# Kernel optimization log

Measured on AMD Instinct MI355X. Metric: run time of the kernel, lower is better.

Reference implementation:

```python
import math
import jax, jax.numpy as jnp
from jax import lax
import numpy as np

D_MODEL = 2048
BATCH = 8
SEQ = 2048
DEPTH = 2

HEAD_DIM = 64
BLOCK_Q = 128
EPS = 1e-6
NEG = -1e30
BIG = 1e4
N_BUCKETS = 32
MAX_DISTANCE = 128
A_HEADS = 16
A_KV_HEADS = 2
A_WINDOW = 128
B_HEADS = 16
B_KV_GROUPS = 2
CMP_BLOCK = 32
CMP_STRIDE = 16
CMP_HIDDEN = 256
SLC_BLOCK = 64
SLC_TOPK = 8
B_WINDOW = 512
N_GATES = 3
BIAS_HEADS = A_HEADS + B_HEADS
A_Q = A_HEADS * HEAD_DIM
A_KV = A_KV_HEADS * HEAD_DIM
B_Q = B_HEADS * HEAD_DIM
B_KV = B_KV_GROUPS * HEAD_DIM
EVEN_SPLITS = [A_Q, A_KV, A_KV, B_Q, B_KV, B_KV, B_KV, B_KV, B_KV, B_KV, B_HEADS * N_GATES]
EVEN_IN = sum(EVEN_SPLITS)
EVEN_OUT = A_Q + B_Q
C_HEADS = 16
Q_LORA = 768
KV_LORA = 512
NOPE_DIM = 128
ROPE_DIM = 64
V_DIM = 128
ROPE_THETA = 10000.0
ODD_IN = Q_LORA + KV_LORA + ROPE_DIM
ODD_OUT = C_HEADS * V_DIM
D_FF = 4 * D_MODEL


def rmsnorm(x, g):
    xf = x.astype(jnp.float32)
    y = xf * lax.rsqrt(jnp.mean(xf * xf, axis=-1, keepdims=True) + EPS)
    return (y * g.astype(jnp.float32)).astype(x.dtype)


def t5_bucket(dist):
    dist = jnp.maximum(dist, 0)
    max_exact = N_BUCKETS // 2
    d = jnp.maximum(dist, 1).astype(jnp.float32)
    large = max_exact + (jnp.log(d / max_exact) / math.log(MAX_DISTANCE / max_exact)
                         * (N_BUCKETS - max_exact)).astype(jnp.int32)
    large = jnp.minimum(large, N_BUCKETS - 1)
    return jnp.where(dist < max_exact, dist, large)


def softmax_f32(logits):
    return jax.nn.softmax(logits.astype(jnp.float32), axis=-1)


def band_keys(k, n_prev):
    b, s, g, d = k.shape
    nb = s // BLOCK_Q
    kb = k.reshape(b, nb, BLOCK_Q, g, d)
    kp = jnp.pad(kb, ((0, 0), (n_prev, 0), (0, 0), (0, 0), (0, 0)))
    return jnp.concatenate([kp[:, j:j + nb] for j in range(n_prev + 1)], axis=2)


def banded_gqa(q, k, v, window, bias_table, sinks=None):
    b, s, h, d = q.shape
    g = k.shape[2]
    hpg = h // g
    nb = s // BLOCK_Q
    n_prev = (window - 1 + BLOCK_Q - 1) // BLOCK_Q
    kl = (n_prev + 1) * BLOCK_Q
    kb = band_keys(k, n_prev)
    vb = band_keys(v, n_prev)
    qb = q.reshape(b, nb, BLOCK_Q, g, hpg, d)
    logits = jnp.einsum('bnqgjd,bnkgd->bngjqk', qb, kb).astype(jnp.float32) * (d ** -0.5)
    qpos = jnp.arange(nb)[:, None] * BLOCK_Q + jnp.arange(BLOCK_Q)[None]
    kpos = (jnp.arange(nb)[:, None] - n_prev) * BLOCK_Q + jnp.arange(kl)[None]
    dist = qpos[:, :, None] - kpos[:, None, :]
    valid = (dist >= 0) & (dist < window) & (kpos[:, None, :] >= 0)
    bias = bias_table[t5_bucket(dist)].astype(jnp.float32)
    bias = bias.reshape(nb, BLOCK_Q, kl, g, hpg).transpose(0, 3, 4, 1, 2)
    logits = jnp.where(valid[:, None, None], logits + bias, NEG)
    if sinks is not None:
        sink = sinks.astype(jnp.float32).reshape(g, hpg)[None, None, :, :, None, None]
        sink = jnp.broadcast_to(sink, logits.shape[:-1] + (1,))
        p = softmax_f32(jnp.concatenate([logits, sink], axis=-1))[..., :-1]
    else:
        p = softmax_f32(logits)
    out = jnp.einsum('bngjqk,bnkgd->bnqgjd', p.astype(v.dtype), vb)
    return out.reshape(b, s, h, d)


def compress_blocks(k, pos_emb, w1, w2):
    b, s, g, d = k.shape
    nc = (s - CMP_BLOCK) // CMP_STRIDE + 1
    idx = jnp.arange(nc)[:, None] * CMP_STRIDE + jnp.arange(CMP_BLOCK)[None]
    blocks = k[:, idx] + pos_emb[:, None, :]
    blocks = blocks.transpose(0, 1, 3, 2, 4).reshape(b, nc, g, CMP_BLOCK * d)
    return jax.nn.gelu(blocks @ w1) @ w2


def nsa_attention(q, kc_raw, vc_raw, ks, vs, kw, vw, gates, bias_table,
                  cmp_pos_k, cmp_pos_v, cmp_k_w1, cmp_k_w2, cmp_v_w1, cmp_v_w2):
    b, s, h, d = q.shape
    g = kc_raw.shape[2]
    hpg = h // g
    scale = d ** -0.5
    tpos = jnp.arange(s)
    kc = compress_blocks(kc_raw, cmp_pos_k, cmp_k_w1, cmp_k_w2)
    vc = compress_blocks(vc_raw, cmp_pos_v, cmp_v_w1, cmp_v_w2)
    nc = kc.shape[1]
    qg = q.reshape(b, s, g, hpg, d)
    logits = jnp.einsum('bsgjd,bcgd->bgjsc', qg, kc).astype(jnp.float32) * scale
    cend = jnp.arange(nc) * CMP_STRIDE + CMP_BLOCK - 1
    cdist = tpos[:, None] - cend[None, :]
    cbias = bias_table[t5_bucket(cdist)].astype(jnp.float32)
    cbias = cbias.reshape(s, nc, g, hpg).transpose(2, 3, 0, 1)
    logits = jnp.where(cdist >= 0, logits + cbias, NEG)
    any_visible = (tpos >= CMP_BLOCK - 1).astype(jnp.float32)[:, None]
    p_cmp = softmax_f32(logits) * any_visible
    o_cmp = jnp.einsum('bgjsc,bcgd->bsgjd', p_cmp.astype(vc.dtype), vc).reshape(b, s, h, d)
    ns = s // SLC_BLOCK
    c_start = np.arange(nc) * CMP_STRIDE
    s_start = np.arange(ns) * SLC_BLOCK
    overlap = ((c_start[:, None] <= s_start[None] + SLC_BLOCK - 1) &
               (c_start[:, None] + CMP_BLOCK - 1 >= s_start[None])).astype(np.float32)
    p_slc = jnp.einsum('bgsc,cn->bgsn', p_cmp.sum(axis=2), jnp.asarray(overlap))
    blk = jnp.arange(ns)[None, :]
    cur = tpos[:, None] // SLC_BLOCK
    forced = (blk == 0) | (blk == cur) | (blk == cur - 1)
    future = blk * SLC_BLOCK > tpos[:, None]
    score = jnp.where(future, NEG, jnp.where(forced, BIG, p_slc))
    k_eff = min(SLC_TOPK, ns)
    _, sel = lax.top_k(score, k_eff)
    kblk = ks.reshape(b, ns, SLC_BLOCK, g, d).transpose(0, 3, 1, 2, 4)
    vblk = vs.reshape(b, ns, SLC_BLOCK, g, d).transpose(0, 3, 1, 2, 4)
    bi = jnp.arange(b)[:, None, None, None]
    gi = jnp.arange(g)[None, :, None, None]
    table_g = bias_table.reshape(N_BUCKETS, g, hpg)
    nb = s // BLOCK_Q

    def slc_chunk(args):
        qc, selc, qpos = args
        kg = kblk[bi, gi, selc]
        vg = vblk[bi, gi, selc]
        lg = jnp.einsum('bqgjd,bgqkld->bgjqkl', qc, kg).astype(jnp.float32) * scale
        kpos = selc[..., None] * SLC_BLOCK + jnp.arange(SLC_BLOCK)
        dist = qpos[None, None, :, None, None] - kpos
        bias = table_g[t5_bucket(dist), gi[..., None]].astype(jnp.float32)
        bias = bias.transpose(0, 1, 5, 2, 3, 4)
        lg = jnp.where((dist >= 0)[:, :, None], lg + bias, NEG)
        shp = lg.shape
        p = softmax_f32(lg.reshape(shp[:4] + (shp[4] * shp[5],))).reshape(shp)
        return jnp.einsum('bgjqkl,bgqkld->bqgjd', p.astype(vg.dtype), vg)

    q_chunks = qg.reshape(b, nb, BLOCK_Q, g, hpg, d).transpose(1, 0, 2, 3, 4, 5)
    sel_chunks = sel.reshape(b, g, nb, BLOCK_Q, k_eff).transpose(2, 0, 1, 3, 4)
    pos_chunks = tpos.reshape(nb, BLOCK_Q)
    o_slc = lax.map(slc_chunk, (q_chunks, sel_chunks, pos_chunks))
    o_slc = o_slc.transpose(1, 0, 2, 3, 4, 5).reshape(b, s, h, d)
    o_win = banded_gqa(q, kw, vw, B_WINDOW, bias_table)
    gt = jax.nn.sigmoid(gates.astype(jnp.float32)).astype(q.dtype)
    return gt[..., 0:1] * o_cmp + gt[..., 1:2] * o_slc + gt[..., 2:3] * o_win


def even_mixer(h, w_in, sinks, rel_bias, cmp_pos_k, cmp_pos_v, cmp_k_w1, cmp_k_w2,
               cmp_v_w1, cmp_v_w2, w_out):
    b, s, _ = h.shape
    proj = h @ w_in
    cuts = [int(c) for c in np.cumsum(EVEN_SPLITS)[:-1]]
    qa, ka, va, qb, kcb, vcb, ksb, vsb, kwb, vwb, gate = jnp.split(proj, cuts, axis=-1)
    heads = lambda t, n: t.reshape(b, s, n, HEAD_DIM)
    o_a = banded_gqa(heads(qa, A_HEADS), heads(ka, A_KV_HEADS), heads(va, A_KV_HEADS),
                     A_WINDOW, rel_bias[:, :A_HEADS], sinks)
    o_b = nsa_attention(heads(qb, B_HEADS), heads(kcb, B_KV_GROUPS), heads(vcb, B_KV_GROUPS),
                        heads(ksb, B_KV_GROUPS), heads(vsb, B_KV_GROUPS),
                        heads(kwb, B_KV_GROUPS), heads(vwb, B_KV_GROUPS),
                        gate.reshape(b, s, B_HEADS, N_GATES), rel_bias[:, A_HEADS:],
                        cmp_pos_k, cmp_pos_v, cmp_k_w1, cmp_k_w2, cmp_v_w1, cmp_v_w2)
    o = jnp.concatenate([o_a.reshape(b, s, A_Q), o_b.reshape(b, s, B_Q)], axis=-1)
    return o @ w_out


def apply_rope(x, cos, sin):
    half = x.shape[-1] // 2
    x1, x2 = x[..., :half], x[..., half:]
    return jnp.concatenate([x1 * cos - x2 * sin, x2 * cos + x1 * sin], axis=-1).astype(x.dtype)


def odd_mixer(h, w_in, q_norm, w_q_up, kv_norm, w_kv_up, w_out):
    b, s, _ = h.shape
    proj = h @ w_in
    cq, ckv, k_rope = jnp.split(proj, [Q_LORA, Q_LORA + KV_LORA], axis=-1)
    q = (rmsnorm(cq, q_norm) @ w_q_up).reshape(b, s, C_HEADS, NOPE_DIM + ROPE_DIM)
    q_nope, q_rope = q[..., :NOPE_DIM], q[..., NOPE_DIM:]
    kv = (rmsnorm(ckv, kv_norm) @ w_kv_up).reshape(b, s, C_HEADS, NOPE_DIM + V_DIM)
    k_nope, v = kv[..., :NOPE_DIM], kv[..., NOPE_DIM:]
    inv = 1.0 / (ROPE_THETA ** (jnp.arange(0, ROPE_DIM, 2, dtype=jnp.float32) / ROPE_DIM))
    ang = jnp.arange(s, dtype=jnp.float32)[:, None] * inv[None]
    cos, sin = jnp.cos(ang), jnp.sin(ang)
    q_rope = apply_rope(q_rope, cos[None, :, None, :], sin[None, :, None, :])
    k_rope = apply_rope(k_rope, cos[None], sin[None])
    scale = (NOPE_DIM + ROPE_DIM) ** -0.5
    kpos = jnp.arange(s)
    nb = s // BLOCK_Q

    def att_chunk(args):
        qn, qr, qpos = args
        lg = (jnp.einsum('bqhd,bkhd->bhqk', qn, k_nope) +
              jnp.einsum('bqhr,bkr->bhqk', qr, k_rope)).astype(jnp.float32) * scale
        lg = jnp.where(kpos[None, :] <= qpos[:, None], lg, NEG)
        p = softmax_f32(lg)
        return jnp.einsum('bhqk,bkhd->bqhd', p.astype(v.dtype), v)

    qn_c = q_nope.reshape(b, nb, BLOCK_Q, C_HEADS, NOPE_DIM).transpose(1, 0, 2, 3, 4)
    qr_c = q_rope.reshape(b, nb, BLOCK_Q, C_HEADS, ROPE_DIM).transpose(1, 0, 2, 3, 4)
    o = lax.map(att_chunk, (qn_c, qr_c, kpos.reshape(nb, BLOCK_Q)))
    o = o.transpose(1, 0, 2, 3, 4).reshape(b, s, ODD_OUT)
    return o @ w_out


def sqrelu_mlp(h, w_up, w_down):
    return jnp.square(jax.nn.relu(h @ w_up)) @ w_down


def setup_inputs(seed: int = 0) -> dict:
    key = jax.random.key(seed)
    ks = iter(jax.random.split(key, 40))
    ne = (DEPTH + 1) // 2
    no = DEPTH // 2
    f32 = jnp.float32

    def nrm(shape, fan_in):
        return jax.random.normal(next(ks), shape, f32) * (fan_in ** -0.5)

    def gain(shape):
        return 1.0 + 0.02 * jax.random.normal(next(ks), shape, f32)

    def small(shape, s):
        return s * jax.random.normal(next(ks), shape, f32)

# ... rest of the reference not shown
```

## Files before the change

kernel.hip:

```cpp
#include <hip/hip_runtime.h>
#include <hip/hip_cooperative_groups.h>
#include <cstdio>
#include <cstdint>
namespace cg = cooperative_groups;

#define DI __device__ __forceinline__
#define LAS __attribute__((address_space(3)))
typedef unsigned short bf16_t;
typedef short bf16x8 __attribute__((ext_vector_type(8)));
typedef short s16x4 __attribute__((ext_vector_type(4)));
typedef float f32x4 __attribute__((ext_vector_type(4)));
typedef float f32x2 __attribute__((ext_vector_type(2)));
typedef float f32x16 __attribute__((ext_vector_type(16)));
typedef unsigned u32x4 __attribute__((ext_vector_type(4)));
typedef unsigned u32x2 __attribute__((ext_vector_type(2)));
typedef __bf16 bf16v2 __attribute__((ext_vector_type(2)));

DI unsigned pk2(float lo, float hi) { bf16v2 v = {(__bf16)lo, (__bf16)hi}; return __builtin_bit_cast(unsigned, v); }
DI int fresh_lane() { int l; asm volatile("v_mbcnt_lo_u32_b32 %0, -1, 0\n\tv_mbcnt_hi_u32_b32 %0, -1, %0" : "=v"(l)); return l; }
DI float shflx(float v, int lane, int k) { return __int_as_float(__builtin_amdgcn_ds_bpermute((lane ^ k) << 2, __float_as_int(v))); }
DI unsigned shflxu(unsigned v, int lane, int k) { return (unsigned)__builtin_amdgcn_ds_bpermute((lane ^ k) << 2, (int)v); }
DI float bflo(unsigned u) { return __uint_as_float(u << 16); }
DI float bfhi(unsigned u) { return __uint_as_float(u & 0xffff0000u); }
DI float bf2f(bf16_t v) { return __uint_as_float(((unsigned)v) << 16); }
// ... 251 lines not shown
        if constexpr (ALIGN_EPI) { if (wr == 1) PG8_BAR; }
    }
    PG8_WAIT_V(0);
    if constexpr (!ALIGN_EPI) { if (wr == 0) PG8_BAR; }
    PG8_BAR;
    if constexpr (Epi::AFTER_DRAIN) { E.fused(acc, cur, wr, wc, fr, fq, lds, wid, lane); S.done(cur); }
#undef PG8_SA
#undef PG8_SB
#undef PG8_STAGE
#undef PG8_LDA
#undef PG8_LDB
#undef PG8_MMA
#undef PG8_WAIT_V
#undef PG8_WAIT_L
#undef PG8_BAR
#undef PG8_SCHED
}
}

#define MFMA32(a, b, c) __builtin_amdgcn_mfma_f32_32x32x16_bf16((a), (b), (c), 0, 0, 0)
DI int crow(int reg, int h) { return (reg & 3) + 8 * (reg >> 2) + 4 * h; }
DI float fexp2(float x) { return __builtin_amdgcn_exp2f(x); }
DI bf16x8 pack8(const f32x16& x, int s) {
    u32x4 p; p.x = pk2(x[8 * s + 0], x[8 * s + 1]); p.y = pk2(x[8 * s + 2], x[8 * s + 3]); p.z = pk2(x[8 * s + 4], x[8 * s + 5]); p.w = pk2(x[8 * s + 6], x[8 * s + 7]);
    return __builtin_bit_cast(bf16x8, p);
}
DI bf16x8 tr_pair(LAS const unsigned char* p0, LAS const unsigned char* p1) {
    const s16x4 lo = __builtin_amdgcn_ds_read_tr16_b64_v4i16((LAS s16x4*)p0);
    const s16x4 hi = __builtin_amdgcn_ds_read_tr16_b64_v4i16((LAS s16x4*)p1);
    return __builtin_shufflevector(lo, hi, 0, 1, 2, 3, 4, 5, 6, 7);
}
template <int DQK, int KSTR> DI f32x16 st_block(const bf16x8 (&qf)[DQK / 16], LAS const unsigned char* Kt, int kb, int r, int h) {
    f32x16 s;
#pragma unroll
    for (int i = 0; i < 16; ++i) s[i] = 0.f;
    LAS const unsigned char* kp = Kt + (32 * kb + r) * KSTR + 16 * h;
#pragma unroll
    for (int kk = 0; kk < DQK / 16; ++kk) { const bf16x8 kf = *(LAS const bf16x8*)(kp + 32 * kk); s = MFMA32(kf, qf[kk], s); }
    return s;
}
template <int DV, int VSTR> DI void pv_block(f32x16 (&o)[DV / 32], const f32x16& p, LAS const unsigned char* Vt, int kb, int vlane) {
#pragma unroll
    for (int st = 0; st < 2; ++st) {
        const bf16x8 pf = pack8(p, st);
        LAS const unsigned char* vp = Vt + vlane + (32 * kb + 16 * st) * VSTR;
#pragma unroll
        for (int db = 0; db < DV / 32; ++db) { const bf16x8 vf = tr_pair(vp + 64 * db, vp + 8 * VSTR + 64 * db); o[db] = MFMA32(vf, pf, o[db]); }
    }
}
#define SCHED_FENCE() __builtin_amdgcn_sched_barrier(0)
#ifndef TC_CUT
#define TC_CUT 0
#endif
template <int DQK, int DV, int KSTR, int VSTR, int EARLYV>
DI void tile_qk(const bf16x8 (&qf)[DQK / 16], LAS const unsigned char* Kt, LAS const unsigned char* Vt, int r, int h, int vlane, f32x16& s0, f32x16& s1, bf16x8 (&vf0)[DV / 32]) {
    constexpr int NKK = DQK / 16, KC = 2, NCH = NKK / KC, NDB = DV / 32;
    static_assert(NKK % KC == 0, "chunking");
#pragma unroll
    for (int i = 0; i < 16; ++i) { s0[i] = 0.f; s1[i] = 0.f; }
    LAS const unsigned char* kp = Kt + r * KSTR + 16 * h;
    bf16x8 ka[2][KC], kb[2][KC];
#pragma unroll
    for (int kk = 0; kk < KC; ++kk) { ka[0][kk] = *(LAS const bf16x8*)(kp + 32 * kk); kb[0][kk] = *(LAS const bf16x8*)(kp + 32 * KSTR + 32 * kk); }
    LAS const unsigned char* vp = Vt + vlane;
    if (EARLYV >= 2) {
#pragma unroll
        for (int db = 0; db < NDB; ++db) vf0[db] = tr_pair(vp + 64 * db, vp + 8 * VSTR + 64 * db);
    }
#pragma unroll
    for (int c = 0; c < NCH; ++c) {
        if (c + 1 < NCH) {
#pragma unroll
            for (int kk = 0; kk < KC; ++kk) { ka[(c + 1) & 1][kk] = *(LAS const bf16x8*)(kp + 32 * ((c + 1) * KC + kk)); kb[(c + 1) & 1][kk] = *(LAS const bf16x8*)(kp + 32 * KSTR + 32 * ((c + 1) * KC + kk)); }
        }
        SCHED_FENCE();
#pragma unroll
        for (int kk = 0; kk < KC; ++kk) { s0 = MFMA32(ka[c & 1][kk], qf[c * KC + kk], s0); s1 = MFMA32(kb[c & 1][kk], qf[c * KC + kk], s1); }
        SCHED_FENCE();
    }
}
template <int DV, int VSTR, bool PLAINB, int EARLYV, class Fix>
DI void tile_sv(LAS const unsigned char* Vt, f32x16& s0, f32x16& s1, bf16x8 (&vf0)[DV / 32], f32x16 (&o)[DV / 32], float& m, float& l, int r, int h, int vlane, const Fix& fix, const bool plain, const float pb) {
    constexpr int NDB = DV / 32;
    LAS const unsigned char* vp = Vt + vlane;
    bf16x8 vf1[NDB];
    if (EARLYV < 2) {
#pragma unroll
        for (int db = 0; db < NDB; ++db) vf0[db] = tr_pair(vp + 64 * db, vp + 8 * VSTR + 64 * db);
    }
    if (EARLYV >= 1) {
#pragma unroll
        for (int db = 0; db < NDB; ++db) vf1[db] = tr_pair(vp + 16 * VSTR + 64 * db, vp + 24 * VSTR + 64 * db);
    }
    if (plain) {
        if (PLAINB) {
#pragma unroll
            for (int i = 0; i < 16; ++i) { s0[i] += pb; s1[i] += pb; }
        }
    } else {
#pragma unroll
        for (int i = 0; i < 16; ++i) s0[i] = fix(s0[i], crow(i, h));
        SCHED_FENCE();
#pragma unroll
        for (int i = 0; i < 16; ++i) s1[i] = fix(s1[i], 32 + crow(i, h));
        SCHED_FENCE();
    }
    float mx = NEGBIG;
#pragma unroll
    for (int i = 0; i < 16; ++i) mx = fmaxf(mx, fmaxf(s0[i], s1[i]));
    mx = fmaxf(mx, shflx(mx, r + 32 * h, 32));
    const float m_old = m, mn = fmaxf(m, mx), alpha = fexp2(m - mn);
    float rs = 0.f;
#pragma unroll
    for (int i = 0; i < 16; ++i) { s0[i] = fexp2(s0[i] - mn); s1[i] = fexp2(s1[i] - mn); rs += s0[i] + s1[i]; }
    rs += shflx(rs, r + 32 * h, 32);
    l = l * alpha + rs; m = mn;
    if (__any(mx > m_old)) {
#pragma unroll
        for (int db = 0; db < NDB; ++db) o[db] = o[db] * alpha;
    }
    SCHED_FENCE();
    if (EARLYV < 1) {
#pragma unroll
        for (int db = 0; db < NDB; ++db) vf1[db] = tr_pair(vp + 16 * VSTR + 64 * db, vp + 24 * VSTR + 64 * db);
    }
    {   const bf16x8 pf = pack8(s0, 0); SCHED_FENCE();
#pragma unroll
        for (int db = 0; db < NDB; ++db) o[db] = MFMA32(vf0[db], pf, o[db]);
#pragma unroll
        for (int db = 0; db < NDB; ++db) vf0[db] = tr_pair(vp + 32 * VSTR + 64 * db, vp + 40 * VSTR + 64 * db);
        SCHED_FENCE(); }
    {   const bf16x8 pf = pack8(s0, 1); SCHED_FENCE();
#pragma unroll
        for (int db = 0; db < NDB; ++db) o[db] = MFMA32(vf1[db], pf, o[db]);
#pragma unroll
        for (int db = 0; db < NDB; ++db) vf1[db] = tr_pair(vp + 48 * VSTR + 64 * db, vp + 56 * VSTR + 64 * db);
        SCHED_FENCE(); }
    {   const bf16x8 pf = pack8(s1, 0); SCHED_FENCE();
#pragma unroll
        for (int db = 0; db < NDB; ++db) o[db] = MFMA32(vf0[db], pf, o[db]);
        SCHED_FENCE(); }
    {   const bf16x8 pf = pack8(s1, 1); SCHED_FENCE();
#pragma unroll
        for (int db = 0; db < NDB; ++db) o[db] = MFMA32(vf1[db], pf, o[db]);
        SCHED_FENCE(); }
}
template <int DQK, int DV, int KSTR, int VSTR, bool PLAINB, int EARLYV, class Fix>
DI void tile_compute(const bf16x8 (&qf)[DQK / 16], LAS const unsigned char* Kt, LAS const unsigned char* Vt, f32x16 (&o)[DV / 32], float& m, float& l, int r, int h, int vlane, const Fix& fix, const bool plain, const float pb) {
    f32x16 s0, s1; bf16x8 vf0[DV / 32];
    tile_qk<DQK, DV, KSTR, VSTR, EARLYV>(qf, Kt, Vt, r, h, vlane, s0, s1, vf0);
    tile_sv<DV, VSTR, PLAINB, EARLYV>(Vt, s0, s1, vf0, o, m, l, r, h, vlane, fix, plain, pb);
}

constexpr int L0_KSTR = 144, L0_VSTR = 192, L0_KSZ = 64 * L0_KSTR, L0_BUF = L0_KSZ + 64 * L0_VSTR;
constexpr int OFIN_OFF = 2 * L0_BUF, MISC_OFF = 110592, BT_OFF = MISC_OFF, PSUM_OFF = MISC_OFF + 4096, PSLC_OFF = PSUM_OFF + 16384, SEL_OFF = PSLC_OFF + 32 * 33 * 4, SLOT_OFF = SEL_OFF + 128;
constexpr int LDS_BYTES = 139264;
static_assert(OFIN_OFF + 65536 <= MISC_OFF && SLOT_OFF + 4 <= LDS_BYTES - 16 && 8 * 16640 - 768 <= LDS_BYTES - 16, "LDS map");
struct KVSrc { const bf16_t* k; const bf16_t* v; int stride; };

template <int MODE> struct Fix0 {
    int tq, kpos0, W; LAS const float* bt; bool far, selbit; float bfar;
    DI float operator()(float s, int kl) const {
        if (MODE == 2) { const int c = kpos0 + kl, cd = tq - (16 * c + 31); const bool ok = cd >= 0 && c < 127; const int dd = cd < 0 ? 0 : (cd > 127 ? 127 : cd); return ok ? s + bt[dd] : NEGBIG; }
        const int dist = tq - (kpos0 + kl);
        const bool ok = MODE == 0 ? ((unsigned)dist < (unsigned)W) : (selbit && dist >= 0);
        float b = bfar; if (!far) { const int dd = dist < 0 ? 0 : (dist > 127 ? 127 : dist); b = bt[dd]; }
        return ok ? s + b : NEGBIG;
    }
};
struct FixPlain { float b; DI float operator()(float s, int) const { return s + b; } };
struct FixNone { DI float operator()(float s, int) const { return s; } };
DI u32x4 ldg16(const bf16_t* p) { return *(const u32x4*)p; }
template <int MODE, int EARLYV> DI void l0_run(unsigned tiles, const KVSrc src, LAS unsigned char* lds, const bf16x8 (&qf)[4], f32x16 (&o)[2], float& m, float& l,
                                   int tq, int t0, int W, unsigned selmask, LAS const float* bt, int tid, int r, int h, int vlane) {
    if (tiles == 0u) return;
    const int lrow = tid >> 3, lch = tid & 7; const unsigned goff = (unsigned)(lrow * src.stride + lch * 8) * 2u;
#define L0_LD(base, j) (*(const u32x4*)((const char*)((base) + (size_t)(64 * (j)) * src.stride) + goff))
    int jn = __builtin_ctz(tiles); tiles &= tiles - 1;
    {
        const u32x4 kreg = L0_LD(src.k, jn), vreg = L0_LD(src.v, jn);
        *(LAS u32x4*)(lds + lrow * L0_KSTR + lch * 16) = kreg; *(LAS u32x4*)(lds + L0_KSZ + lrow * L0_VSTR + lch * 16) = vreg;
    }
    __syncthreads();
    int buf = 0;
    for (;;) {
        const int j = jn; const bool more = tiles != 0u;
        u32x4 kreg, vreg;
        if (more) { jn = __builtin_ctz(tiles); tiles &= tiles - 1;
            kreg = L0_LD(src.k, jn); vreg = L0_LD(src.v, jn); }
        Fix0<MODE> fx; fx.tq = tq; fx.kpos0 = 64 * j; fx.W = W; fx.bt = bt; fx.bfar = bt[127];
        fx.far = (MODE != 2) && (t0 - (64 * j + 63) >= 113); fx.selbit = (selmask >> j) & 1u;
        LAS unsigned char* B = lds + buf * L0_BUF;
        bool plain = false;
        if (MODE == 0) plain = fx.far && (t0 + 31 - 64 * j < W);
        if (MODE == 1) plain = fx.far && __all(fx.selbit);
        tile_compute<64, 64, L0_KSTR, L0_VSTR, true, EARLYV>(qf, B, B + L0_KSZ, o, m, l, r, h, vlane, fx, plain, fx.bfar);
        if (more) { LAS unsigned char* Bn = lds + (buf ^ 1) * L0_BUF; *(LAS u32x4*)(Bn + lrow * L0_KSTR + lch * 16) = kreg; *(LAS u32x4*)(Bn + L0_KSZ + lrow * L0_VSTR + lch * 16) = vreg; }
        __syncthreads();
        if (!more) break;
        buf ^= 1;
    }
#undef L0_LD
}
DI int next_item(unsigned* ctr, LAS int* slot, int wave) {
    __syncthreads();
    if (wave == 0 && fresh_lane() == 0) *slot = (int)atomicAdd(ctr, 1u);
    __syncthreads();
    return *slot;
}
DI unsigned band_mask(int t0, int W) { const int lo = (t0 - W + 1 < 0 ? 0 : t0 - W + 1) >> 6, hi = (t0 + 31) >> 6; return (hi == 31 ? 0xffffffffu : ((1u << (hi + 1)) - 1u)) & ~((1u << lo) - 1u); }
template <int NDB> DI void store_o(const f32x16 (&o)[NDB], bf16_t* orow, int h) {
#pragma unroll
    for (int db = 0; db < NDB; ++db)
#pragma unroll
        for (int g = 0; g < 4; ++g) { u32x2 w; w.x = pk2(o[db][4 * g], o[db][4 * g + 1]); w.y = pk2(o[db][4 * g + 2], o[db][4 * g + 3]); *(u32x2*)(orow + 32 * db + 8 * g + 4 * h) = w; }
}

struct Ptrs {
    const float* in[23]; float* out; unsigned char* ws;
};
DI float sigmoidf_(float x) { return 1.0f / (1.0f + __expf(-x)); }

DI void mixerA_item(int item, unsigned char* ws, const float* sinks, LAS unsigned char* lds, int tid, int wave, int lane) {
    lane = fresh_lane(); tid = wave * 64 + lane;
    const int tt = item & 63, bg = item >> 6, b = bg >> 1, g = bg & 1, t0 = 32 * tt, hq = g * 8 + wave, r = lane & 31, h = lane >> 5, tq = t0 + r;
    const bf16_t* P0 = (const bf16_t*)(ws + WS_P0); const float* biasT = (const float*)(ws + WS_BIAS);
    LAS float* bt = (LAS float*)(lds + BT_OFF) + wave * 128; bt[lane] = biasT[hq * 128 + lane]; bt[lane + 64] = biasT[hq * 128 + lane + 64];
    const int i16 = lane & 15, vlane = ((i16 >> 2) + 4 * h) * L0_VSTR + 32 * ((lane >> 4) & 1) + 8 * (i16 & 3);
    const size_t rowb = (size_t)(b * SEQ + tq);
    bf16x8 qf[4];
#pragma unroll
    for (int kk = 0; kk < 4; ++kk) qf[kk] = __builtin_bit_cast(bf16x8, ldg16(P0 + rowb * EINP + hq * 64 + 16 * kk + 8 * h));
    f32x16 o[2];
#pragma unroll
    for (int i = 0; i < 16; ++i) { o[0][i] = 0.f; o[1][i] = 0.f; }
    float m = sinks[hq] * LOG2E, l = 1.0f;
    KVSrc src; src.k = P0 + (size_t)b * SEQ * EINP + 1024 + g * 64; src.v = P0 + (size_t)b * SEQ * EINP + 1152 + g * 64; src.stride = EINP;
    l0_run<0, 2>(band_mask(t0, 128), src, lds, qf, o, m, l, tq, t0, 128, 0u, bt, tid, r, h, vlane);
    const float inv = 1.0f / l; o[0] = o[0] * inv; o[1] = o[1] * inv;
    store_o<2>(o, (bf16_t*)(ws + WS_OB0) + rowb * DM + hq * 64, h);
}

DI void mixerB_item(int item, unsigned char* ws, LAS unsigned char* lds, int tid, int wave, int lane) {
    lane = fresh_lane(); tid = wave * 64 + lane;
    const int tt = 63 - (item >> 4), bg = item & 15, b = bg >> 1, g = bg & 1, t0 = 32 * tt, hq = g * 8 + wave, r = lane & 31, h = lane >> 5, tq = t0 + r;
    const bf16_t* P0 = (const bf16_t*)(ws + WS_P0); const float* biasT = (const float*)(ws + WS_BIAS);
    LAS float* bt = (LAS float*)(lds + BT_OFF) + wave * 128; bt[lane] = biasT[(16 + hq) * 128 + lane]; bt[lane + 64] = biasT[(16 + hq) * 128 + lane + 64];
    LAS unsigned* psum = (LAS unsigned*)(lds + PSUM_OFF); LAS unsigned* pslc = (LAS unsigned*)(lds + PSLC_OFF); LAS unsigned* sel = (LAS unsigned*)(lds + SEL_OFF);
    for (int i = tid; i < 4096; i += NTHR) psum[i] = 0u;
    const int i16 = lane & 15, vlane = ((i16 >> 2) + 4 * h) * L0_VSTR + 32 * ((lane >> 4) & 1) + 8 * (i16 & 3);
    const size_t rowb = (size_t)(b * SEQ + tq);
    bf16x8 qf[4];
#pragma unroll
    for (int kk = 0; kk < 4; ++kk) qf[kk] = __builtin_bit_cast(bf16x8, ldg16(P0 + rowb * EINP + 1280 + hq * 64 + 16 * kk + 8 * h));
    const bf16_t* gp = P0 + rowb * EINP + 3072 + hq * 3;
    f32x16 o[2];
    LAS float* OF = (LAS float*)(lds + OFIN_OFF) + tid;
    {
        const bf16_t* KC = (const bf16_t*)(ws + WS_KC); const bf16_t* VC = (const bf16_t*)(ws + WS_VC);
        const int lrow = tid >> 3, lch = tid & 7;
#pragma unroll
        for (int jt = 0; jt < 2; ++jt) {
            const size_t off = ((size_t)(b * 128 + 64 * jt + lrow) * 2 + g) * 64 + lch * 8;
            LAS unsigned char* B = lds + jt * L0_BUF;
            *(LAS u32x4*)(B + lrow * L0_KSTR + lch * 16) = ldg16(KC + off); *(LAS u32x4*)(B + L0_KSZ + lrow * L0_VSTR + lch * 16) = ldg16(VC + off);
        }
        __syncthreads();
#pragma unroll
        for (int i = 0; i < 16; ++i) { o[0][i] = 0.f; o[1][i] = 0.f; }
        float m = NEGBIG, l = 0.f;
        Fix0<2> fx; fx.tq = tq; fx.W = 0; fx.bt = bt; fx.far = false; fx.selbit = false; fx.bfar = 0.f;
        fx.kpos0 = 0;  tile_compute<64, 64, L0_KSTR, L0_VSTR, false, 0>(qf, lds, lds + L0_KSZ, o, m, l, r, h, vlane, fx, false, 0.f);
        fx.kpos0 = 64; tile_compute<64, 64, L0_KSTR, L0_VSTR, false, 0>(qf, lds + L0_BUF, lds + L0_BUF + L0_KSZ, o, m, l, r, h, vlane, fx, false, 0.f);
        const float inv = (tq >= 31 ? 1.0f : 0.0f) / l;
#pragma unroll 1
        for (int q = 0; q < 4; ++q) {
            f32x16 s = st_block<64, L0_KSTR>(qf, lds + (q >> 1) * L0_BUF, q & 1, r, h);
            fx.kpos0 = 64 * (q >> 1);
            LAS unsigned* pr = psum + r * 128 + 32 * q + 4 * h;
#pragma unroll
            for (int i = 0; i < 16; ++i) { const float p = fexp2(fx(s[i], 32 * (q & 1) + crow(i, h)) - m) * inv;
                __hip_atomic_fetch_add(pr + (i & 3) + 8 * (i >> 2), (unsigned)(p * 268435456.0f + 0.5f), __ATOMIC_RELAXED, __HIP_MEMORY_SCOPE_WORKGROUP); }
        }
        o[0] = o[0] * inv; o[1] = o[1] * inv;
        const float g0 = sigmoidf_(bf2f(gp[0]));
#pragma unroll
        for (int i = 0; i < 16; ++i) { OF[i * NTHR] = o[0][i] * g0; OF[(16 + i) * NTHR] = o[1][i] * g0; }
        asm volatile("" ::: "memory");
    }
    __syncthreads();
    {
        const int tok = tid >> 4, nn = tid & 15;
#pragma unroll
        for (int e = 0; e < 2; ++e) { const int n = nn + 16 * e; const int c0 = (4 * n - 1 < 0) ? 0 : 4 * n - 1, c1 = (4 * n + 3 > 126) ? 126 : 4 * n + 3; unsigned v = 0u;
            for (int c = c0; c <= c1; ++c) v += psum[tok * 128 + c];
            pslc[tok * 33 + n] = v; }
        __syncthreads();
        const int t = t0 + tok, cur = t >> 6, quota = 8 - (cur == 0 ? 1 : (cur == 1 ? 2 : 3));
        bool sb[2];
#pragma unroll
        for (int e = 0; e < 2; ++e) { const int n = nn + 16 * e;
            const bool forced = (n == 0) || (n == cur) || (n == cur - 1), cand = (n >= 1) && (n <= cur - 2);
            const unsigned v = pslc[tok * 33 + n]; int rank = 0;
            _Pragma("unroll 1") for (int n2 = 1; n2 <= cur - 2; ++n2) { const unsigned v2 = pslc[tok * 33 + n2]; rank += (v2 > v || (v2 == v && n2 < n)) ? 1 : 0; }
            sb[e] = forced || (cand && rank < quota); }
        const unsigned long long b0 = __ballot(sb[0]), b1 = __ballot(sb[1]);
        const int k = (lane >> 4);
        if (nn == 0) sel[tok] = (unsigned)((b0 >> (16 * k)) & 0xffffull) | ((unsigned)((b1 >> (16 * k)) & 0xffffull) << 16);
        __syncthreads();
    }
    const unsigned selm = sel[r];
    unsigned U = selm;
#pragma unroll
    for (int d = 1; d < 32; d <<= 1) U |= shflxu(U, lane, d);
    U = (unsigned)__builtin_amdgcn_readfirstlane((int)U);
    const size_t bbase = (size_t)b * SEQ * EINP;
    {
#pragma unroll
        for (int i = 0; i < 16; ++i) { o[0][i] = 0.f; o[1][i] = 0.f; }
        float m = NEGBIG, l = 0.f;
        KVSrc src; src.k = P0 + bbase + 2560 + g * 64; src.v = P0 + bbase + 2688 + g * 64; src.stride = EINP;
        l0_run<1, 0>(U, src, lds, qf, o, m, l, tq, t0, 0, selm, bt, tid, r, h, vlane);
        const float sc = sigmoidf_(bf2f(gp[1])) / l;
#pragma unroll
        for (int i = 0; i < 16; ++i) { OF[i * NTHR] += o[0][i] * sc; OF[(16 + i) * NTHR] += o[1][i] * sc; }
        asm volatile("" ::: "memory");
    }
    {
#pragma unroll
        for (int i = 0; i < 16; ++i) { o[0][i] = 0.f; o[1][i] = 0.f; }
        float m = NEGBIG, l = 0.f;
        KVSrc src; src.k = P0 + bbase + 2816 + g * 64; src.v = P0 + bbase + 2944 + g * 64; src.stride = EINP;
        l0_run<0, 0>(band_mask(t0, 512), src, lds, qf, o, m, l, tq, t0, 512, 0u, bt, tid, r, h, vlane);
        const float sc = sigmoidf_(bf2f(gp[2])) / l;
#pragma unroll
        for (int i = 0; i < 16; ++i) { o[0][i] = OF[i * NTHR] + o[0][i] * sc; o[1][i] = OF[(16 + i) * NTHR] + o[1][i] * sc; }
    }
    store_o<2>(o, (bf16_t*)(ws + WS_OB0) + rowb * DM + 1024 + hq * 64, h);
}

DI float gelu_tanh(float x) { const float u = 0.7978845608028654f * (x + 0.044715f * x * x * x); return 0.5f * x * (1.0f + tanhf(u)); }
DI void compress_item(int item, unsigned char* ws, const float* pos_k, const float* pos_v, LAS unsigned char* lds, int tid, int wave, int lane) {
    lane = fresh_lane(); tid = wave * 64 + lane;
    const int kv = item >> 6, rb = item & 63, r = lane & 31, h = lane >> 5;
    const bf16_t* P0 = (const bf16_t*)(ws + WS_P0);
    const float* pos = kv ? pos_v : pos_k;
    const bf16_t* w1t = (const bf16_t*)(ws + (kv ? WS_CW1V : WS_CW1K)); const bf16_t* w2t = (const bf16_t*)(ws + (kv ? WS_CW2V : WS_CW2K));
    bf16_t* dst = (bf16_t*)(ws + (kv ? WS_VC : WS_KC));
    int rho = 32 * rb + r; if (rho > 2031) rho = 2031;
    const int b = rho / 254, rem = rho % 254, c = rem >> 1, g = rem & 1;
    const bf16_t* src = P0 + (size_t)(b * SEQ + 16 * c) * EINP + (kv ? 2432 : 2304) + g * 64 + 8 * h;
    const bf16_t* wrow = w1t + (size_t)(32 * wave + r) * 2048 + 8 * h;
    const float* prow = pos + 8 * h;
    f32x16 acc;
#pragma unroll
    for (int i = 0; i < 16; ++i) acc[i] = 0.f;
#pragma unroll 4
    for (int kk = 0; kk < 128; ++kk) {
        const int l = kk >> 2, d = 16 * (kk & 3);
        const u32x4 a = ldg16(src + (size_t)l * EINP + d); const f32x4 p0 = *(const f32x4*)(prow + l * 64 + d), p1 = *(const f32x4*)(prow + l * 64 + d + 4);
        u32x4 aa; aa.x = pk2(bflo(a.x) + p0[0], bfhi(a.x) + p0[1]); aa.y = pk2(bflo(a.y) + p0[2], bfhi(a.y) + p0[3]);
        aa.z = pk2(bflo(a.z) + p1[0], bfhi(a.z) + p1[1]); aa.w = pk2(bflo(a.w) + p1[2], bfhi(a.w) + p1[3]);
        const bf16x8 bf = __builtin_bit_cast(bf16x8, ldg16(wrow + 16 * kk));
        acc = MFMA32(__builtin_bit_cast(bf16x8, aa), bf, acc);
    }
    LAS bf16_t* Hs = (LAS bf16_t*)lds;
#pragma unroll
    for (int i = 0; i < 16; ++i) { const float v = gelu_tanh(acc[i]); Hs[crow(i, h) * 264 + 32 * wave + r] = (bf16_t)(pk2(v, 0.f) & 0xffffu); }
    __syncthreads();
    if (wave < 2) {
        f32x16 a2;
#pragma unroll
        for (int i = 0; i < 16; ++i) a2[i] = 0.f;
#pragma unroll
        for (int kk = 0; kk < 16; ++kk) {
            const bf16x8 af = *(LAS const bf16x8*)(Hs + r * 264 + 16 * kk + 8 * h);
            const bf16x8 bf = __builtin_bit_cast(bf16x8, ldg16(w2t + (size_t)(32 * wave + r) * 256 + 16 * kk + 8 * h));
            a2 = MFMA32(af, bf, a2);
        }
#pragma unroll
        for (int i = 0; i < 16; ++i) { const int rr = 32 * rb + crow(i, h);
            if (rr < 2032) { const int b2 = rr / 254, rem2 = rr % 254; dst[((size_t)(b2 * 128 + (rem2 >> 1)) * 2 + (rem2 & 1)) * 64 + 32 * wave + r] = (bf16_t)(pk2(a2[i], 0.f) & 0xffffu); } }
    }
    __syncthreads();
}

constexpr int C_KSTR = 400, C_VSTR = 320, C_KSZ = 64 * C_KSTR, C_BUF = C_KSZ + 64 * C_VSTR;
struct FixC { int tq, kpos0; DI float operator()(float s, int kl) const { return (kpos0 + kl) <= tq ? s : NEGBIG; } };
template <int VAR> DI void mla_item(int item, unsigned char* ws, LAS unsigned char* lds, int tid, int wave, int lane) {
    lane = fresh_lane(); tid = wave * 64 + lane;
    const int qb = 7 - (item >> 7), bh = item & 127, b = bh >> 4, hh = bh & 15, r = lane & 31, h = lane >> 5, tq = qb * 256 + 32 * wave + r;
    const bf16_t* Q1 = (const bf16_t*)(ws + WS_Q1); const bf16_t* KV1 = (const bf16_t*)(ws + WS_KV1); const bf16_t* KR = (const bf16_t*)(ws + WS_KR);
    const int i16 = lane & 15, vlane = ((i16 >> 2) + 4 * h) * C_VSTR + 32 * ((lane >> 4) & 1) + 8 * (i16 & 3);
    const size_t rowb = (size_t)(b * SEQ + tq);
    bf16x8 qf[12];
#pragma unroll
    for (int kk = 0; kk < 12; ++kk) qf[kk] = __builtin_bit_cast(bf16x8, ldg16(Q1 + rowb * QUP + hh * 192 + 16 * kk + 8 * h));
    f32x16 o[4];
#pragma unroll
    for (int d = 0; d < 4; ++d)
#pragma unroll
        for (int i = 0; i < 16; ++i) o[d][i] = 0.f;
    float m = NEGBIG, l = 0.f;
    const int ntile = 4 * qb + 4;
    const bf16_t* kvb = KV1 + (size_t)b * SEQ * KVUP + hh * 256; const bf16_t* krb = KR + (size_t)b * SEQ * 64;
    const int vrow0 = tid >> 4, vch = tid & 15, rrow = tid >> 3, rch = tid & 7;
    const unsigned kvoff = (unsigned)(vrow0 * KVUP + vch * 8) * 2u, kroff = (unsigned)(rrow * 64 + rch * 8) * 2u;
    u32x4 kreg[3], vreg[2];
#define MLA_LOAD(j) do { const char* tb_ = (const char*)(kvb + (size_t)(64 * (j)) * KVUP); const char* rb_ = (const char*)(krb + (size_t)(64 * (j)) * 64); \
        kreg[0] = *(const u32x4*)(tb_ + kvoff); kreg[1] = *(const u32x4*)(tb_ + kvoff + 32u * KVUP * 2u); kreg[2] = *(const u32x4*)(rb_ + kroff); \
        vreg[0] = *(const u32x4*)(tb_ + kvoff + 256u); vreg[1] = *(const u32x4*)(tb_ + kvoff + 32u * KVUP * 2u + 256u); } while (0)
#define MLA_STORE(B) do { *(LAS u32x4*)((B) + vrow0 * C_KSTR + vch * 16) = kreg[0]; *(LAS u32x4*)((B) + (vrow0 + 32) * C_KSTR + vch * 16) = kreg[1]; *(LAS u32x4*)((B) + rrow * C_KSTR + 256 + rch * 16) = kreg[2]; \
        *(LAS u32x4*)((B) + C_KSZ + vrow0 * C_VSTR + vch * 16) = vreg[0]; *(LAS u32x4*)((B) + C_KSZ + (vrow0 + 32) * C_VSTR + vch * 16) = vreg[1]; } while (0)
    MLA_LOAD(0); MLA_STORE(lds);
    __syncthreads();
    const int tqmax = qb * 256 + 32 * wave + 31;
    for (int j = 0; j < ntile; ++j) {
        const bool more = (j + 1 < ntile);
        if (more) MLA_LOAD(j + 1);
        LAS unsigned char* B = lds + (j & 1) * C_BUF;
        if (64 * j <= tqmax) {
            FixC fx; fx.tq = tq; fx.kpos0 = 64 * j;
            tile_compute<192, 128, C_KSTR, C_VSTR, false, 1>(qf, B, B + C_KSZ, o, m, l, r, h, vlane, fx, 64 * j + 63 <= tqmax - 31  , 0.f);
        }
        if (more) { LAS unsigned char* Bn = lds + ((j + 1) & 1) * C_BUF; MLA_STORE(Bn); }
        __syncthreads();
    }
#undef MLA_LOAD
#undef MLA_STORE
    const float inv = 1.0f / l;
#pragma unroll
    for (int d = 0; d < 4; ++d) o[d] = o[d] * inv;
    store_o<4>(o, (bf16_t*)(ws + WS_OB1) + rowb * DM + hh * 128, h);
}

DI float wave_sum(float v, int lane) {
#pragma unroll
    for (int o = 1; o < 64; o <<= 1) v += shflx(v, lane, o);
    return v;
}
DI void wt_item(const float* W, int K, int N, int nblk, bf16_t* WT, const float* gk, int mode, LAS float* scr, int item, int lane) {
    const int kb = item / nblk, nb = item % nblk, k0 = 64 * kb, n0 = 64 * nb;
    const int lr = lane >> 4, lc = 4 * (lane & 15);
    const bool cvalid = (n0 + lc) < N;
    const float* wp = W + (size_t)(k0 + lr) * N + n0 + lc;
    f32x4 v[16];
#pragma unroll
    for (int r = 0; r < 16; ++r) v[r] = cvalid ? *(const f32x4*)(wp + (size_t)(4 * r) * N) : (f32x4){0.f, 0.f, 0.f, 0.f};
    if (gk) {
#pragma unroll
        for (int r = 0; r < 16; ++r) v[r] = v[r] * gk[k0 + 4 * r + lr];
    }
#pragma unroll
    for (int r = 0; r < 16; ++r) { LAS float* q = scr + (4 * r + lr) * 65 + lc; q[0] = v[r][0]; q[1] = v[r][1]; q[2] = v[r][2]; q[3] = v[r][3]; }
    const int nl = lane >> 3, c = lane & 7;
#pragma unroll
    for (int i = 0; i < 8; ++i) {
        const int ln = 8 * i + nl, n = n0 + ln; int srcl = ln; float scale = 1.0f;
        if (mode == 1) { if (n < 1024 || (n >= 1280 && n < 2304)) scale = 0.125f * LOG2E; }
        else if (mode == 2) { if (n >= 1280 && n < 1344) srcl = (ln >> 1) + 32 * (ln & 1); }
        else if (mode == 3) { if ((n % 192) >= 128) srcl = (ln >> 1) + 32 * (ln & 1); scale = 0.07216878364870322f * LOG2E; }
        const LAS float* sp = scr + (8 * c) * 65 + srcl;
        u32x4 o; o.x = pk2(sp[0 * 65] * scale, sp[1 * 65] * scale); o.y = pk2(sp[2 * 65] * scale, sp[3 * 65] * scale);
        o.z = pk2(sp[4 * 65] * scale, sp[5 * 65] * scale); o.w = pk2(sp[6 * 65] * scale, sp[7 * 65] * scale);
        *(u32x4*)(WT + (size_t)n * K + k0 + 8 * c) = o;
    }
}
#define WT_JOB(W_, K_, N_, NPAD_, DST_, GK_, MODE_) do { const int nblk_ = (NPAD_) / 64, cnt_ = ((K_) / 64) * nblk_; int first_ = (gw - wt_base) % ngw; if (first_ < 0) first_ += ngw; \
    for (int it_ = first_; it_ < cnt_; it_ += ngw) wt_item((W_), (K_), (N_), nblk_, (bf16_t*)(ws + (DST_)), (GK_), (MODE_), scr, it_, lane); wt_base = (wt_base + cnt_) % ngw; } while (0)
DI int t5_bucket(int d) {
    if (d < 16) return d;
    const int v = 16 + (int)(logf((float)d / 16.0f) / 2.0794415416798357f * 16.0f);
    return v > 31 ? 31 : v;
}

#define CAS __attribute__((address_space(4)))
DI const float* inp(int i) { const CAS char* ka = (const CAS char*)__builtin_amdgcn_kernarg_segment_ptr(); asm volatile("" : "+s"(ka)); return ((const float* const CAS*)ka)[i]; }
DI unsigned xcc_id() { return (unsigned)__builtin_amdgcn_s_getreg((3 << 11) | 20) & 7u; }
#ifndef REP_P0
#define REP_P0 0
#endif
#ifndef REP_A
#define REP_A 0
#endif
#ifndef REP_B
#define REP_B 0
// ... 284 lines not shown
```

Measured before the change: 3.691 ms.

## Prefetch two KV tiles ahead and rematerialize row indices to relieve register pressure

The layer-0 attention loop now keeps two tiles of K/V global loads in flight instead of one. It replaces the post-store __syncthreads with an explicit lgkmcnt wait plus barrier. Row offsets, gate pointers and the slot pointer are recomputed late behind asm barriers so they do not occupy registers across the attention loop, and the MLA epilogue uses a hardware reciprocal. New optional tile_qk/tile_sv variants and helpers (single-buffered K loads, early V prefetch, split softmax/PV) are added. Holding an extra prefetch stage raises VGPR use, which could lower occupancy.

```diff
diff --git a/kernel.hip b/kernel.hip
--- a/kernel.hip
+++ b/kernel.hip
@@ -327,7 +327,7 @@
 #ifndef TC_CUT
 #define TC_CUT 0
 #endif
-template <int DQK, int DV, int KSTR, int VSTR, int EARLYV>
+template <int DQK, int DV, int KSTR, int VSTR, int EARLYV, bool DBUF = true>
 DI void tile_qk(const bf16x8 (&qf)[DQK / 16], LAS const unsigned char* Kt, LAS const unsigned char* Vt, int r, int h, int vlane, f32x16& s0, f32x16& s1, bf16x8 (&vf0)[DV / 32]) {
     constexpr int NKK = DQK / 16, KC = 2, NCH = NKK / KC, NDB = DV / 32;
     static_assert(NKK % KC == 0, "chunking");
@@ -335,8 +335,10 @@
     for (int i = 0; i < 16; ++i) { s0[i] = 0.f; s1[i] = 0.f; }
     LAS const unsigned char* kp = Kt + r * KSTR + 16 * h;
     bf16x8 ka[2][KC], kb[2][KC];
-#pragma unroll
-    for (int kk = 0; kk < KC; ++kk) { ka[0][kk] = *(LAS const bf16x8*)(kp + 32 * kk); kb[0][kk] = *(LAS const bf16x8*)(kp + 32 * KSTR + 32 * kk); }
+    if (DBUF) {
+#pragma unroll
+        for (int kk = 0; kk < KC; ++kk) { ka[0][kk] = *(LAS const bf16x8*)(kp + 32 * kk); kb[0][kk] = *(LAS const bf16x8*)(kp + 32 * KSTR + 32 * kk); }
+    }
     LAS const unsigned char* vp = Vt + vlane;
     if (EARLYV >= 2) {
 #pragma unroll
@@ -344,13 +346,18 @@
     }
 #pragma unroll
     for (int c = 0; c < NCH; ++c) {
-        if (c + 1 < NCH) {
-#pragma unroll
-            for (int kk = 0; kk < KC; ++kk) { ka[(c + 1) & 1][kk] = *(LAS const bf16x8*)(kp + 32 * ((c + 1) * KC + kk)); kb[(c + 1) & 1][kk] = *(LAS const bf16x8*)(kp + 32 * KSTR + 32 * ((c + 1) * KC + kk)); }
+        if (DBUF) {
+            if (c + 1 < NCH) {
+#pragma unroll
+                for (int kk = 0; kk < KC; ++kk) { ka[(c + 1) & 1][kk] = *(LAS const bf16x8*)(kp + 32 * ((c + 1) * KC + kk)); kb[(c + 1) & 1][kk] = *(LAS const bf16x8*)(kp + 32 * KSTR + 32 * ((c + 1) * KC + kk)); }
+            }
+        } else {
+#pragma unroll
+            for (int kk = 0; kk < KC; ++kk) { ka[0][kk] = *(LAS const bf16x8*)(kp + 32 * (c * KC + kk)); kb[0][kk] = *(LAS const bf16x8*)(kp + 32 * KSTR + 32 * (c * KC + kk)); }
         }
         SCHED_FENCE();
 #pragma unroll
-        for (int kk = 0; kk < KC; ++kk) { s0 = MFMA32(ka[c & 1][kk], qf[c * KC + kk], s0); s1 = MFMA32(kb[c & 1][kk], qf[c * KC + kk], s1); }
+        for (int kk = 0; kk < KC; ++kk) { s0 = MFMA32(ka[DBUF ? (c & 1) : 0][kk], qf[c * KC + kk], s0); s1 = MFMA32(kb[DBUF ? (c & 1) : 0][kk], qf[c * KC + kk], s1); }
         SCHED_FENCE();
     }
 }
@@ -367,6 +374,11 @@
 #pragma unroll
         for (int db = 0; db < NDB; ++db) vf1[db] = tr_pair(vp + 16 * VSTR + 64 * db, vp + 24 * VSTR + 64 * db);
     }
+    bf16x8 vf2[NDB];
+    if (EARLYV >= 3) {
+#pragma unroll
+        for (int db = 0; db < NDB; ++db) vf2[db] = tr_pair(vp + 32 * VSTR + 64 * db, vp + 40 * VSTR + 64 * db);
+    }
     if (plain) {
         if (PLAINB) {
 #pragma unroll
@@ -403,21 +415,23 @@
 #pragma unroll
         for (int db = 0; db < NDB; ++db) o[db] = MFMA32(vf0[db], pf, o[db]);
 #pragma unroll
-        for (int db = 0; db < NDB; ++db) vf0[db] = tr_pair(vp + 32 * VSTR + 64 * db, vp + 40 * VSTR + 64 * db);
+        for (int db = 0; db < NDB; ++db) vf0[db] = EARLYV >= 3 ? tr_pair(vp + 48 * VSTR + 64 * db, vp + 56 * VSTR + 64 * db) : tr_pair(vp + 32 * VSTR + 64 * db, vp + 40 * VSTR + 64 * db);
         SCHED_FENCE(); }
     {   const bf16x8 pf = pack8(s0, 1); SCHED_FENCE();
 #pragma unroll
         for (int db = 0; db < NDB; ++db) o[db] = MFMA32(vf1[db], pf, o[db]);
-#pragma unroll
-        for (int db = 0; db < NDB; ++db) vf1[db] = tr_pair(vp + 48 * VSTR + 64 * db, vp + 56 * VSTR + 64 * db);
+        if (EARLYV < 3) {
+#pragma unroll
+            for (int db = 0; db < NDB; ++db) vf1[db] = tr_pair(vp + 48 * VSTR + 64 * db, vp + 56 * VSTR + 64 * db);
+        }
         SCHED_FENCE(); }
     {   const bf16x8 pf = pack8(s1, 0); SCHED_FENCE();
 #pragma unroll
-        for (int db = 0; db < NDB; ++db) o[db] = MFMA32(vf0[db], pf, o[db]);
+        for (int db = 0; db < NDB; ++db) o[db] = MFMA32(EARLYV >= 3 ? vf2[db] : vf0[db], pf, o[db]);
         SCHED_FENCE(); }
     {   const bf16x8 pf = pack8(s1, 1); SCHED_FENCE();
 #pragma unroll
-        for (int db = 0; db < NDB; ++db) o[db] = MFMA32(vf1[db], pf, o[db]);
+        for (int db = 0; db < NDB; ++db) o[db] = MFMA32(EARLYV >= 3 ? vf0[db] : vf1[db], pf, o[db]);
         SCHED_FENCE(); }
 }
 template <int DQK, int DV, int KSTR, int VSTR, bool PLAINB, int EARLYV, class Fix>
@@ -425,6 +439,49 @@
     f32x16 s0, s1; bf16x8 vf0[DV / 32];
     tile_qk<DQK, DV, KSTR, VSTR, EARLYV>(qf, Kt, Vt, r, h, vlane, s0, s1, vf0);
     tile_sv<DV, VSTR, PLAINB, EARLYV>(Vt, s0, s1, vf0, o, m, l, r, h, vlane, fix, plain, pb);
+}
+
+template <bool PLAINB, int NDB, class Fix>
+DI void tile_softmax(f32x16& s0, f32x16& s1, bf16x8 (&pf)[4], f32x16 (&o)[NDB], float& m, float& l, int r, int h, const Fix& fix, const bool plain, const float pb) {
+    if (plain) {
+        if (PLAINB) {
+#pragma unroll
+            for (int i = 0; i < 16; ++i) { s0[i] += pb; s1[i] += pb; }
+        }
+    } else {
+#pragma unroll
+        for (int i = 0; i < 16; ++i) { s0[i] = fix(s0[i], crow(i, h)); s1[i] = fix(s1[i], 32 + crow(i, h)); }
+    }
+    float mx = NEGBIG;
+#pragma unroll
+    for (int i = 0; i < 16; ++i) mx = fmaxf(mx, fmaxf(s0[i], s1[i]));
+    mx = fmaxf(mx, shflx(mx, r + 32 * h, 32));
+    const float m_old = m, mn = fmaxf(m, mx), alpha = fexp2(m - mn);
+    float rs = 0.f;
+#pragma unroll
+    for (int i = 0; i < 16; ++i) { s0[i] = fexp2(s0[i] - mn); s1[i] = fexp2(s1[i] - mn); rs += s0[i] + s1[i]; }
+    rs += shflx(rs, r + 32 * h, 32);
+    l = l * alpha + rs; m = mn;
+    pf[0] = pack8(s0, 0); pf[1] = pack8(s0, 1); pf[2] = pack8(s1, 0); pf[3] = pack8(s1, 1);
+    if (__any(mx > m_old)) {
+#pragma unroll
+        for (int db = 0; db < NDB; ++db) o[db] = o[db] * alpha;
+    }
+}
+template <int DV, int VSTR>
+DI void tile_pv(LAS const unsigned char* Vt, const bf16x8 (&pfr)[4], f32x16 (&o)[DV / 32], int vlane) {
+    constexpr int NDB = DV / 32;
+    LAS const unsigned char* vp = Vt + vlane;
+#pragma unroll
+    for (int step = 0; step < 4; ++step) {
+        bf16x8 va[NDB];
+#pragma unroll
+        for (int db = 0; db < NDB; ++db) va[db] = tr_pair(vp + (16 * step) * VSTR + 64 * db, vp + (16 * step + 8) * VSTR + 64 * db);
+        SCHED_FENCE();
+#pragma unroll
+        for (int db = 0; db < NDB; ++db) o[db] = MFMA32(va[db], pfr[step], o[db]);
+        SCHED_FENCE();
+    }
 }
 
 constexpr int L0_KSTR = 144, L0_VSTR = 192, L0_KSZ = 64 * L0_KSTR, L0_BUF = L0_KSZ + 64 * L0_VSTR;
@@ -451,18 +508,21 @@
     if (tiles == 0u) return;
     const int lrow = tid >> 3, lch = tid & 7; const unsigned goff = (unsigned)(lrow * src.stride + lch * 8) * 2u;
 #define L0_LD(base, j) (*(const u32x4*)((const char*)((base) + (size_t)(64 * (j)) * src.stride) + goff))
-    int jn = __builtin_ctz(tiles); tiles &= tiles - 1;
-    {
-        const u32x4 kreg = L0_LD(src.k, jn), vreg = L0_LD(src.v, jn);
-        *(LAS u32x4*)(lds + lrow * L0_KSTR + lch * 16) = kreg; *(LAS u32x4*)(lds + L0_KSZ + lrow * L0_VSTR + lch * 16) = vreg;
+#define L0_ST(bufi, kr, vr) do { LAS unsigned char* Bn_ = lds + (bufi) * L0_BUF; *(LAS u32x4*)(Bn_ + lrow * L0_KSTR + lch * 16) = (kr); *(LAS u32x4*)(Bn_ + L0_KSZ + lrow * L0_VSTR + lch * 16) = (vr); } while (0)
+    int j0 = __builtin_ctz(tiles); tiles &= tiles - 1;
+    u32x4 k1 = {0u, 0u, 0u, 0u}, v1 = k1, k2 = k1, v2 = k1;
+    int j1 = -1;
+    {   const u32x4 k0 = L0_LD(src.k, j0), v0 = L0_LD(src.v, j0);
+        if (tiles != 0u) { j1 = __builtin_ctz(tiles); tiles &= tiles - 1; k1 = L0_LD(src.k, j1); v1 = L0_LD(src.v, j1); }
+        L0_ST(0, k0, v0);
     }
     __syncthreads();
-    int buf = 0;
+    int buf = 0, jc = j0;
     for (;;) {
-        const int j = jn; const bool more = tiles != 0u;
-        u32x4 kreg, vreg;
-        if (more) { jn = __builtin_ctz(tiles); tiles &= tiles - 1;
-            kreg = L0_LD(src.k, jn); vreg = L0_LD(src.v, jn); }
+        const bool has1 = j1 >= 0, has2 = tiles != 0u;
+        int j2 = -1;
+        if (has2) { j2 = __builtin_ctz(tiles); tiles &= tiles - 1; k2 = L0_LD(src.k, j2); v2 = L0_LD(src.v, j2); }
+        const int j = jc;
         Fix0<MODE> fx; fx.tq = tq; fx.kpos0 = 64 * j; fx.W = W; fx.bt = bt; fx.bfar = bt[127];
         fx.far = (MODE != 2) && (t0 - (64 * j + 63) >= 113); fx.selbit = (selmask >> j) & 1u;
         LAS unsigned char* B = lds + buf * L0_BUF;
@@ -470,14 +530,17 @@
         if (MODE == 0) plain = fx.far && (t0 + 31 - 64 * j < W);
         if (MODE == 1) plain = fx.far && __all(fx.selbit);
         tile_compute<64, 64, L0_KSTR, L0_VSTR, true, EARLYV>(qf, B, B + L0_KSZ, o, m, l, r, h, vlane, fx, plain, fx.bfar);
-        if (more) { LAS unsigned char* Bn = lds + (buf ^ 1) * L0_BUF; *(LAS u32x4*)(Bn + lrow * L0_KSTR + lch * 16) = kreg; *(LAS u32x4*)(Bn + L0_KSZ + lrow * L0_VSTR + lch * 16) = vreg; }
-        __syncthreads();
-        if (!more) break;
-        buf ^= 1;
+        const int nbuf = buf ^ 1;
+        if (has1) L0_ST(nbuf, k1, v1);
+        asm volatile("s_waitcnt lgkmcnt(0)\n\ts_barrier" ::: "memory");
+        if (!has1) break;
+        buf = nbuf; jc = j1; j1 = j2; k1 = k2; v1 = v2;
     }
 #undef L0_LD
-}
-DI int next_item(unsigned* ctr, LAS int* slot, int wave) {
+#undef L0_ST
+}
+DI int next_item(unsigned* ctr, LAS int* slot_in, int wave) {
+    unsigned so_ = (unsigned)(size_t)slot_in; asm volatile("" : "+s"(so_)); LAS int* slot = (LAS int*)(size_t)so_;
     __syncthreads();
     if (wave == 0 && fresh_lane() == 0) *slot = (int)atomicAdd(ctr, 1u);
     __syncthreads();
@@ -513,7 +576,7 @@
     KVSrc src; src.k = P0 + (size_t)b * SEQ * EINP + 1024 + g * 64; src.v = P0 + (size_t)b * SEQ * EINP + 1152 + g * 64; src.stride = EINP;
     l0_run<0, 2>(band_mask(t0, 128), src, lds, qf, o, m, l, tq, t0, 128, 0u, bt, tid, r, h, vlane);
     const float inv = 1.0f / l; o[0] = o[0] * inv; o[1] = o[1] * inv;
-    store_o<2>(o, (bf16_t*)(ws + WS_OB0) + rowb * DM + hq * 64, h);
+    { int tq_ = tq; asm volatile("" : "+v"(tq_)); store_o<2>(o, (bf16_t*)(ws + WS_OB0) + (size_t)(b * SEQ + tq_) * DM + hq * 64, h); }
 }
 
 DI void mixerB_item(int item, unsigned char* ws, LAS unsigned char* lds, int tid, int wave, int lane) {
@@ -528,7 +591,7 @@
     bf16x8 qf[4];
 #pragma unroll
     for (int kk = 0; kk < 4; ++kk) qf[kk] = __builtin_bit_cast(bf16x8, ldg16(P0 + rowb * EINP + 1280 + hq * 64 + 16 * kk + 8 * h));
-    const bf16_t* gp = P0 + rowb * EINP + 3072 + hq * 3;
+#define B_ROWB() ({ int tq_ = tq; asm volatile("" : "+v"(tq_)); (size_t)(b * SEQ + tq_); })
     f32x16 o[2];
     LAS float* OF = (LAS float*)(lds + OFIN_OFF) + tid;
     {
@@ -558,7 +621,7 @@
                 __hip_atomic_fetch_add(pr + (i & 3) + 8 * (i >> 2), (unsigned)(p * 268435456.0f + 0.5f), __ATOMIC_RELAXED, __HIP_MEMORY_SCOPE_WORKGROUP); }
         }
         o[0] = o[0] * inv; o[1] = o[1] * inv;
-        const float g0 = sigmoidf_(bf2f(gp[0]));
+        const float g0 = sigmoidf_(bf2f(P0[B_ROWB() * EINP + 3072 + hq * 3 + 0]));
 #pragma unroll
         for (int i = 0; i < 16; ++i) { OF[i * NTHR] = o[0][i] * g0; OF[(16 + i) * NTHR] = o[1][i] * g0; }
         asm volatile("" ::: "memory");
@@ -596,7 +659,7 @@
         float m = NEGBIG, l = 0.f;
         KVSrc src; src.k = P0 + bbase + 2560 + g * 64; src.v = P0 + bbase + 2688 + g * 64; src.stride = EINP;
         l0_run<1, 0>(U, src, lds, qf, o, m, l, tq, t0, 0, selm, bt, tid, r, h, vlane);
-        const float sc = sigmoidf_(bf2f(gp[1])) / l;
+        const float sc = sigmoidf_(bf2f(P0[B_ROWB() * EINP + 3072 + hq * 3 + 1])) / l;
 #pragma unroll
         for (int i = 0; i < 16; ++i) { OF[i * NTHR] += o[0][i] * sc; OF[(16 + i) * NTHR] += o[1][i] * sc; }
         asm volatile("" ::: "memory");
@@ -607,11 +670,12 @@
         float m = NEGBIG, l = 0.f;
         KVSrc src; src.k = P0 + bbase + 2816 + g * 64; src.v = P0 + bbase + 2944 + g * 64; src.stride = EINP;
         l0_run<0, 0>(band_mask(t0, 512), src, lds, qf, o, m, l, tq, t0, 512, 0u, bt, tid, r, h, vlane);
-        const float sc = sigmoidf_(bf2f(gp[2])) / l;
+        const float sc = sigmoidf_(bf2f(P0[B_ROWB() * EINP + 3072 + hq * 3 + 2])) / l;
 #pragma unroll
         for (int i = 0; i < 16; ++i) { o[0][i] = OF[i * NTHR] + o[0][i] * sc; o[1][i] = OF[(16 + i) * NTHR] + o[1][i] * sc; }
     }
-    store_o<2>(o, (bf16_t*)(ws + WS_OB0) + rowb * DM + 1024 + hq * 64, h);
+    store_o<2>(o, (bf16_t*)(ws + WS_OB0) + B_ROWB() * DM + 1024 + hq * 64, h);
+#undef B_ROWB
 }
 
 DI float gelu_tanh(float x) { const float u = 0.7978845608028654f * (x + 0.044715f * x * x * x); return 0.5f * x * (1.0f + tanhf(u)); }
@@ -676,7 +740,7 @@
     for (int d = 0; d < 4; ++d)
 #pragma unroll
         for (int i = 0; i < 16; ++i) o[d][i] = 0.f;
-    float m = NEGBIG, l = 0.f;
+    float m, l = 0.f; { unsigned nb_ = 0xf149f2cau; asm volatile("" : "+s"(nb_)); m = __uint_as_float(nb_); }
     const int ntile = 4 * qb + 4;
     const bf16_t* kvb = KV1 + (size_t)b * SEQ * KVUP + hh * 256; const bf16_t* krb = KR + (size_t)b * SEQ * 64;
     const int vrow0 = tid >> 4, vch = tid & 15, rrow = tid >> 3, rch = tid & 7;
@@ -703,10 +767,14 @@
     }
 #undef MLA_LOAD
 #undef MLA_STORE
-    const float inv = 1.0f / l;
+    const float inv = __builtin_amdgcn_rcpf(l);
 #pragma unroll
     for (int d = 0; d < 4; ++d) o[d] = o[d] * inv;
-    store_o<4>(o, (bf16_t*)(ws + WS_OB1) + rowb * DM + hh * 128, h);
+    {
+        int it_ = item; asm volatile("" : "+s"(it_)); const int bh_ = it_ & 127, qb_ = 7 - (it_ >> 7);
+        int ln_ = lane; asm volatile("" : "+v"(ln_));
+        const size_t row_ = (size_t)((bh_ >> 4) * SEQ + qb_ * 256 + 32 * wave + (ln_ & 31));
+        store_o<4>(o, (bf16_t*)(ws + WS_OB1) + row_ * DM + (bh_ & 15) * 128, ln_ >> 5); }
 }
 
 DI float wave_sum(float v, int lane) {
```

Result: no change. 3.680 ms (-0.3%).
